# Performance work log

Hardware: AMD Instinct MI355X
Metric: run time of the kernel (lower is better)

The kernel has to match this reference:

```python
"""Hybrid bidirectional encoder block: parallel gated merge of a short gated convolution
mixer and a bidirectional gated DeltaNet linear-attention mixer, with adaLN conditioning.

Inputs:
  x            (BATCH, SEQ, D_MODEL)      residual stream
  c            (BATCH, D_MODEL)           per-sequence conditioning vector
  per-layer parameters stacked on a leading DEPTH axis
Output:
  y            (BATCH, SEQ, D_MODEL)      final-RMSNormed residual stream
"""
import jax, jax.numpy as jnp
from jax import lax
import numpy as np

D_MODEL = 1024
BATCH = 2
SEQ = 8192
DEPTH = 1

D_CONV = D_MODEL
CONV_A_WIDTH = 3
GDN_HEADS = D_MODEL // 128
HEAD_K = 128
HEAD_V = 128
KEY_DIM = GDN_HEADS * HEAD_K
VAL_DIM = GDN_HEADS * HEAD_V
CONV_QKV_WIDTH = 5
N_DIR = 2
CHUNK = 64
NORM_EPS = 1e-6
L2_EPS = 1e-6
SPLITS = (D_CONV, D_CONV, D_CONV, D_CONV,
          KEY_DIM, KEY_DIM, VAL_DIM, VAL_DIM,
          N_DIR * GDN_HEADS, N_DIR * GDN_HEADS,
          D_MODEL, D_MODEL)
N_IN = sum(SPLITS)


def rmsnorm(x, w):
    xf = x.astype(jnp.float32)
    y = xf * lax.rsqrt(jnp.mean(xf * xf, axis=-1, keepdims=True) + NORM_EPS)
    return (y * w.astype(jnp.float32)).astype(x.dtype)


def l2norm(x):
    return x * lax.rsqrt(jnp.sum(x * x, axis=-1, keepdims=True) + L2_EPS)


def dwconv_centred(x, w):
    k = w.shape[0]
    return lax.conv_general_dilated(
        x, w[:, None, :].astype(x.dtype), window_strides=(1,),
        padding=[(k // 2, k // 2)], dimension_numbers=('NWC', 'WIO', 'NWC'),
        feature_group_count=x.shape[-1])


def gated_delta_chunked(q, k, v, g, beta):
    """Gated delta rule S_t = a_t S_{t-1}(I - b_t k_t k_t^T) + b_t v_t k_t^T, o_t = S_t q_t.
    q, k: (B, H, S, dk) l2-normalised; v: (B, H, S, dv); g: (B, H, S) log-decay; beta: (B, H, S).
    Returns (B, H, S, dv). All float32."""
    bsz, nh, slen, dk = q.shape
    dv = v.shape[-1]
    nc = slen // CHUNK
    q = q * (dk ** -0.5)
    q = q.reshape(bsz, nh, nc, CHUNK, dk)
    k = k.reshape(bsz, nh, nc, CHUNK, dk)
    v = v.reshape(bsz, nh, nc, CHUNK, dv)
    beta = beta.reshape(bsz, nh, nc, CHUNK)
    g = jnp.cumsum(g.reshape(bsz, nh, nc, CHUNK), axis=-1)
    idx = jnp.arange(CHUNK)
    incl = idx[:, None] >= idx[None, :]
    strict = idx[:, None] > idx[None, :]
    diff = g[..., :, None] - g[..., None, :]
    decay = jnp.where(incl, jnp.exp(jnp.where(incl, diff, 0.0)), 0.0)
    kk = jnp.einsum('bhnid,bhnjd->bhnij', k, k)
    lower = jnp.where(strict, beta[..., :, None] * kk * decay, 0.0)
    eye = jnp.eye(CHUNK, dtype=q.dtype)
    tmat = lax.linalg.triangular_solve(eye + lower, jnp.broadcast_to(eye, lower.shape),
                                       left_side=True, lower=True, unit_diagonal=True)
    eg = jnp.exp(g)
    u = jnp.einsum('bhnij,bhnjd->bhnid', tmat, v * beta[..., None])
    w = jnp.einsum('bhnij,bhnjd->bhnid', tmat, k * (beta * eg)[..., None])
    a_qk = jnp.einsum('bhnid,bhnjd->bhnij', q, k) * decay
    q_dec = q * eg[..., None]
    g_last = g[..., -1]
    k_dec = k * jnp.exp(g_last[..., None] - g)[..., None]
    gl = jnp.exp(g_last)
    xs = tuple(jnp.moveaxis(t, 2, 0) for t in (q_dec, k_dec, u, w, a_qk, gl))

    def step(state, inp):
        qd, kd, uu, ww, aqk, gll = inp
        v_new = uu - jnp.einsum('bhcd,bhde->bhce', ww, state)
        o = jnp.einsum('bhcd,bhde->bhce', qd, state) + jnp.einsum('bhij,bhje->bhie', aqk, v_new)
        state = state * gll[..., None, None] + jnp.einsum('bhcd,bhce->bhde', kd, v_new)
        return state, o

    state0 = jnp.zeros((bsz, nh, dk, dv), jnp.float32)
    _, o = lax.scan(step, state0, xs)
    return jnp.moveaxis(o, 0, 2).reshape(bsz, nh, slen, dv)


def setup_inputs(seed: int = 0) -> dict:
    key = jax.random.key(seed)
    ks = jax.random.split(key, 16)
    f32 = jnp.float32
    x = jax.random.normal(ks[0], (BATCH, SEQ, D_MODEL), f32)
    c = jax.random.normal(ks[1], (BATCH, D_MODEL), f32)
    w_ada = jax.random.normal(ks[2], (DEPTH, D_MODEL, 3 * D_MODEL), f32) * D_MODEL ** -0.5
    b_ada = jax.random.normal(ks[3], (DEPTH, 3 * D_MODEL), f32) * 0.02
    norm_w = 1.0 + 0.01 * jax.random.normal(ks[4], (DEPTH, D_MODEL), f32)
    w_in = jax.random.normal(ks[5], (DEPTH, D_MODEL, N_IN), f32) * D_MODEL ** -0.5
    conv_a_w = jax.random.normal(ks[6], (DEPTH, CONV_A_WIDTH, D_CONV), f32) * CONV_A_WIDTH ** -0.5
    conv_qkv_w = jax.random.normal(ks[7], (DEPTH, CONV_QKV_WIDTH, 2 * KEY_DIM + VAL_DIM), f32) * CONV_QKV_WIDTH ** -0.5
    a_log = jnp.log(jax.random.uniform(ks[8], (DEPTH, N_DIR, GDN_HEADS), f32, 1.0, 16.0))
    dt = jnp.exp(jax.random.uniform(ks[9], (DEPTH, N_DIR, GDN_HEADS), f32,
                                    float(np.log(1e-3)), float(np.log(1e-1))))
    dt_bias = dt + jnp.log(-jnp.expm1(-dt))
    gdn_norm_w = 1.0 + 0.01 * jax.random.normal(ks[10], (DEPTH, HEAD_V), f32)
    w_pa = jax.random.normal(ks[11], (DEPTH, D_CONV, D_MODEL), f32) * D_CONV ** -0.5
    w_pb = jax.random.normal(ks[12], (DEPTH, VAL_DIM, D_MODEL), f32) * VAL_DIM ** -0.5
    w_o = jax.random.normal(ks[13], (DEPTH, D_MODEL, D_MODEL), f32) * D_MODEL ** -0.5
    final_norm_w = 1.0 + 0.01 * jax.random.normal(ks[14], (D_MODEL,), f32)
    return {"x": x, "c": c, "w_ada": w_ada, "b_ada": b_ada, "norm_w": norm_w, "w_in": w_in,
            "conv_a_w": conv_a_w, "conv_qkv_w": conv_qkv_w, "a_log": a_log, "dt_bias": dt_bias,
            "gdn_norm_w": gdn_norm_w, "w_pa": w_pa, "w_pb": w_pb, "w_o": w_o,
            "final_norm_w": final_norm_w}


def reference(x, c, w_ada, b_ada, norm_w, w_in, conv_a_w, conv_qkv_w, a_log, dt_bias,
              gdn_norm_w, w_pa, w_pb, w_o, final_norm_w):
    bsz, slen, _ = x.shape
    dt_ = x.dtype
    split_pts = [int(p) for p in np.cumsum(SPLITS)[:-1]]
    for l in range(DEPTH):
        mod = jax.nn.silu(c) @ w_ada[l] + b_ada[l]
        shift, scale, gate = jnp.split(mod, 3, axis=-1)
        h = rmsnorm(x, norm_w[l]) * (1.0 + scale[:, None, :]) + shift[:, None, :]

        proj = h @ w_in[l]
        (a_bg, a_cg, a_x, a_z, q, k, v, z_b, a_raw, b_raw,
         gate_a_raw, gate_b_raw) = jnp.split(proj, split_pts, axis=-1)

        ya = a_cg * dwconv_centred(a_bg * a_x, conv_a_w[l])
        ya = ya * jax.nn.silu(a_z)
        ya = ya @ w_pa[l]

        qkv = jax.nn.silu(dwconv_centred(jnp.concatenate([q, k, v], axis=-1), conv_qkv_w[l]))
        q, k, v = jnp.split(qkv, [KEY_DIM, 2 * KEY_DIM], axis=-1)
        q = l2norm(q.astype(jnp.float32).reshape(bsz, slen, GDN_HEADS, HEAD_K))
        k = l2norm(k.astype(jnp.float32).reshape(bsz, slen, GDN_HEADS, HEAD_K))
        v = v.astype(jnp.float32).reshape(bsz, slen, GDN_HEADS, HEAD_V)
        a_raw = a_raw.astype(jnp.float32).reshape(bsz, slen, N_DIR, GDN_HEADS)
        b_raw = b_raw.astype(jnp.float32).reshape(bsz, slen, N_DIR, GDN_HEADS)
        g = -jnp.exp(a_log[l].astype(jnp.float32)) * jax.nn.softplus(a_raw + dt_bias[l].astype(jnp.float32))
        beta = jax.nn.sigmoid(b_raw)
        q2 = jnp.concatenate([q, jnp.flip(q, 1)], axis=2)
        k2 = jnp.concatenate([k, jnp.flip(k, 1)], axis=2)
        v2 = jnp.concatenate([v, jnp.flip(v, 1)], axis=2)
        g2 = jnp.concatenate([g[:, :, 0], jnp.flip(g[:, :, 1], 1)], axis=2)
        b2 = jnp.concatenate([beta[:, :, 0], jnp.flip(beta[:, :, 1], 1)], axis=2)
        o = gated_delta_chunked(jnp.swapaxes(q2, 1, 2), jnp.swapaxes(k2, 1, 2),
                                jnp.swapaxes(v2, 1, 2), jnp.swapaxes(g2, 1, 2),
                                jnp.swapaxes(b2, 1, 2))
        o = o[:, :GDN_HEADS] + jnp.flip(o[:, GDN_HEADS:], axis=2)
        o = jnp.swapaxes(o, 1, 2)
        o = o * lax.rsqrt(jnp.mean(o * o, axis=-1, keepdims=True) + NORM_EPS) * gdn_norm_w[l].astype(jnp.float32)
        z = z_b.astype(jnp.float32).reshape(bsz, slen, GDN_HEADS, HEAD_V)
        yb = (o * jax.nn.silu(z)).reshape(bsz, slen, VAL_DIM).astype(dt_)
        yb = yb @ w_pb[l]

        merged = jax.nn.sigmoid(gate_a_raw) * ya + jax.nn.sigmoid(gate_b_raw) * yb
        x = x + gate[:, None, :] * (merged @ w_o[l])
    return rmsnorm(x, final_norm_w)
```

## Files before the change

kernel.hip:

```cpp
#include <hip/hip_runtime.h>
#include <hip/hip_cooperative_groups.h>
#include <cstdio>
#include <cstdint>
namespace cg = cooperative_groups;

#define DI __device__ __forceinline__
#define PG8_LAS __attribute__((address_space(3)))
typedef unsigned short bf16_t;
typedef short bf16x8 __attribute__((ext_vector_type(8)));
typedef float f32x4 __attribute__((ext_vector_type(4)));
typedef float f32x2 __attribute__((ext_vector_type(2)));
typedef unsigned u32x4 __attribute__((ext_vector_type(4)));
typedef unsigned u32x2 __attribute__((ext_vector_type(2)));

namespace pg8 {
constexpr int BM = 256, BK = 64, HALF = 128, HTB = HALF * BK * 2, STAGE_BYTES = 8 * HTB, NXCD = 8, WGM = 8;
__host__ __device__ __forceinline__ int lds_byte(int r, int c) { const int st = (r >> 4) * 2 + (c >> 5), rr = r & 15, cc = c & 31, ob = rr * 64 + cc * 2; return st * 1024 + (ob ^ (((ob >> 9) & 1) << 5)); }
__host__ __device__ __forceinline__ void stage_rc(int b, int& R, int& C) { const int st = b / 1024, sb = b % 1024, swz = sb ^ (((sb >> 9) & 1) << 5); R = (st >> 1) * 16 + swz / 64; C = (st & 1) * 32 + (swz % 64) / 2; }
__host__ __device__ __forceinline__ int perm32(int rho) { const int n = rho >> 4, i = rho & 15; return 8 * (i >> 2) + 4 * n + (i & 3); }
struct Unit { int pm, pn; };
struct Gemm { const bf16_t* A; const bf16_t* Bt; int M, N, K; };
struct StaticOrder {
    int nM, nN, nwg, G, c;
    __host__ __device__ void init(int M, int N, int G_, int c_) { nM = M / BM; nN = N / BM; nwg = nM * nN; G = G_; c = c_; }
// ... 144 lines not shown
DI float bf_lo(unsigned u) { return __uint_as_float(u << 16); }
DI float bf_hi(unsigned u) { return __uint_as_float(u & 0xffff0000u); }
DI float bf1(bf16_t u) { return __uint_as_float(((unsigned)u) << 16); }
DI float sigmoidf_(float x) { return __builtin_amdgcn_rcpf(1.0f + __expf(-x)); }
DI float siluf_(float x) { return x * __builtin_amdgcn_rcpf(1.0f + __expf(-x)); }
DI float softplusf_(float x) { return fmaxf(x, 0.f) + log1pf(__expf(-fabsf(x))); }
#define DPP_F(v, ctrl) __builtin_bit_cast(float, __builtin_amdgcn_mov_dpp(__builtin_bit_cast(int, (v)), (ctrl), 0xF, 0xF, true))
DI float row16_sum(float v) {
    v += DPP_F(v, 0xB1);
    v += DPP_F(v, 0x4E);
    v += DPP_F(v, 0x141);
    v += DPP_F(v, 0x140);
    return v;
}
DI float wave_sum(float v) {
    v = row16_sum(v);
    return __builtin_bit_cast(float, __builtin_amdgcn_readlane(__builtin_bit_cast(int, v), 0)) + __builtin_bit_cast(float, __builtin_amdgcn_readlane(__builtin_bit_cast(int, v), 16))
         + __builtin_bit_cast(float, __builtin_amdgcn_readlane(__builtin_bit_cast(int, v), 32)) + __builtin_bit_cast(float, __builtin_amdgcn_readlane(__builtin_bit_cast(int, v), 48));
}
DI int permpos(int dk) { const int loc = dk & 31; return (dk & ~31) + 8 * ((loc >> 2) & 3) + 4 * (loc >> 4) + (loc & 3); }
DI int win_src_col(int d) {
    if (d < 2048) { const int i = d >> 8, w = d & 255; return w < 128 ? (128 * i + w) : (2048 + 128 * i + (w - 128)); }
    if (d < 4096) { const int i = (d - 2048) >> 8, w = d & 255; return w < 128 ? (1024 + 128 * i + w) : (3072 + 128 * i + (w - 128)); }
    if (d < 5120) return 8224 + (d - 4096);
    if (d < 6144) return 9248 + (d - 5120);
    if (d < 7168) return 7168 + (d - 6144);
    if (d < 10240) return 4096 + (d - 7168);
    if (d < 10272) return 8192 + (d - 10240);
    return -1;
}

struct EpiA {
    static constexpr bool PERM = true, AFTER_DRAIN = false;
    bf16_t *PR, *SG;
    DI void operator()(const f32x4 (&acc)[2][2][4][2], const pg8::Unit& u, int wr, int wc, int fr, int fq) const {
        const int row0 = u.pm * 256 + wr * 64 + fr, pn = u.pn;
        if (pn < 16) {
            bf16_t* O = PR + (size_t)(pn >> 3) * (UNIT / 2) + (size_t)(128 * (pn & 7) + 32 * wc + 8 * fq);
#pragma unroll
            for (int ai = 0; ai < 2; ++ai)
#pragma unroll
                for (int m = 0; m < 4; ++m) {
                    float o[8];
#pragma unroll
                    for (int n = 0; n < 2; ++n)
#pragma unroll
                        for (int j = 0; j < 4; ++j) { const float a = acc[ai][0][m][n][j], b = acc[ai][1][m][n][j]; o[4 * n + j] = pn < 8 ? a * b : a * siluf_(b); }
                    u32x4 w; w.x = cvt_pk_bf16(o[0], o[1]); w.y = cvt_pk_bf16(o[2], o[3]); w.z = cvt_pk_bf16(o[4], o[5]); w.w = cvt_pk_bf16(o[6], o[7]);
                    store_wt16(O + (size_t)(row0 + ai * 128 + m * 16) * D, w);
                }
        } else {
            const int g = (pn - 16) >> 2;
            bf16_t* O = SG + (size_t)g * (UNIT / 2) + (size_t)(256 * ((pn - 16) & 3) + 32 * wc + 8 * fq);
#pragma unroll
            for (int ai = 0; ai < 2; ++ai)
#pragma unroll
                for (int m = 0; m < 4; ++m)
#pragma unroll
                    for (int bj = 0; bj < 2; ++bj) {
                        float o[8];
#pragma unroll
                        for (int n = 0; n < 2; ++n)
#pragma unroll
                            for (int j = 0; j < 4; ++j) { const float a = acc[ai][bj][m][n][j]; o[4 * n + j] = g == 2 ? siluf_(a) : sigmoidf_(a); }
                        u32x4 w; w.x = cvt_pk_bf16(o[0], o[1]); w.y = cvt_pk_bf16(o[2], o[3]); w.z = cvt_pk_bf16(o[4], o[5]); w.w = cvt_pk_bf16(o[6], o[7]);
                        store_wt16(O + (size_t)(row0 + ai * 128 + m * 16) * D + bj * 128, w);
                    }
        }
    }
};
struct EpiB {
    static constexpr bool PERM = true, AFTER_DRAIN = false;
    bf16_t* QKV;
    DI void operator()(const f32x4 (&acc)[2][2][4][2], const pg8::Unit& u, int wr, int wc, int fr, int fq) const {
        const int row0 = u.pm * 256 + wr * 64 + fr, pn = u.pn;
        bf16_t* O = QKV + (size_t)(pn >> 2) * (UNIT / 2) + (size_t)(256 * (pn & 3) + 32 * wc + 8 * fq);
#pragma unroll
        for (int ai = 0; ai < 2; ++ai)
#pragma unroll
            for (int m = 0; m < 4; ++m)
#pragma unroll
                for (int bj = 0; bj < 2; ++bj) {
                    const f32x4 v0 = acc[ai][bj][m][0], v1 = acc[ai][bj][m][1];
                    u32x4 w; w.x = cvt_pk_bf16(v0[0], v0[1]); w.y = cvt_pk_bf16(v0[2], v0[3]); w.z = cvt_pk_bf16(v1[0], v1[1]); w.w = cvt_pk_bf16(v1[2], v1[3]);
                    store_wt16(O + (size_t)(row0 + ai * 128 + m * 16) * D + bj * 128, w);
                }
    }
};
struct EpiYa {
    static constexpr bool PERM = true, AFTER_DRAIN = false;
    bf16_t* SGA;
    DI void operator()(const f32x4 (&acc)[2][2][4][2], const pg8::Unit& u, int wr, int wc, int fr, int fq) const {
        const int row0 = u.pm * 256 + wr * 64 + fr; bf16_t* O = SGA + (size_t)(256 * u.pn + 32 * wc + 8 * fq);
#pragma unroll
        for (int ai = 0; ai < 2; ++ai)
#pragma unroll
            for (int m = 0; m < 4; ++m)
#pragma unroll
                for (int bj = 0; bj < 2; ++bj) {
                    u32x4* p = (u32x4*)(O + (size_t)(row0 + ai * 128 + m * 16) * D + bj * 128);
                    const u32x4 s = *p; const f32x4 v0 = acc[ai][bj][m][0], v1 = acc[ai][bj][m][1];
                    u32x4 w; w.x = cvt_pk_bf16(bf_lo(s.x) * v0[0], bf_hi(s.x) * v0[1]); w.y = cvt_pk_bf16(bf_lo(s.y) * v0[2], bf_hi(s.y) * v0[3]);
                    w.z = cvt_pk_bf16(bf_lo(s.z) * v1[0], bf_hi(s.z) * v1[1]); w.w = cvt_pk_bf16(bf_lo(s.w) * v1[2], bf_hi(s.w) * v1[3]);
                    *p = w;
                }
    }
};
struct EpiYb {
    static constexpr bool PERM = true, AFTER_DRAIN = false;
    bf16_t* MA; const bf16_t* SGB;
    DI void operator()(const f32x4 (&acc)[2][2][4][2], const pg8::Unit& u, int wr, int wc, int fr, int fq) const {
        const int row0 = u.pm * 256 + wr * 64 + fr; const size_t c0 = (size_t)(256 * u.pn + 32 * wc + 8 * fq);
#pragma unroll
        for (int ai = 0; ai < 2; ++ai)
#pragma unroll
            for (int m = 0; m < 4; ++m)
#pragma unroll
                for (int bj = 0; bj < 2; ++bj) {
                    const size_t off = (size_t)(row0 + ai * 128 + m * 16) * D + bj * 128 + c0;
                    u32x4* p = (u32x4*)(MA + off); const u32x4 a = *p; const u32x4 s = *(const u32x4*)(SGB + off);
                    const f32x4 v0 = acc[ai][bj][m][0], v1 = acc[ai][bj][m][1];
                    u32x4 w; w.x = cvt_pk_bf16(bf_lo(a.x) + bf_lo(s.x) * v0[0], bf_hi(a.x) + bf_hi(s.x) * v0[1]); w.y = cvt_pk_bf16(bf_lo(a.y) + bf_lo(s.y) * v0[2], bf_hi(a.y) + bf_hi(s.y) * v0[3]);
                    w.z = cvt_pk_bf16(bf_lo(a.z) + bf_lo(s.z) * v1[0], bf_hi(a.z) + bf_hi(s.z) * v1[1]); w.w = cvt_pk_bf16(bf_lo(a.w) + bf_lo(s.w) * v1[2], bf_hi(a.w) + bf_hi(s.w) * v1[3]);
                    store_wt16(p, w);
                }
    }
};
struct EpiOut {
    static constexpr bool PERM = true, AFTER_DRAIN = false;
    const float* X; const float* GATE; float* XN;
    DI void operator()(const f32x4 (&acc)[2][2][4][2], const pg8::Unit& u, int wr, int wc, int fr, int fq) const {
        const int row0 = u.pm * 256 + wr * 64 + fr; const int c0 = 256 * u.pn + 32 * wc + 8 * fq;
        const float* gp = GATE + (size_t)((u.pm * 256) / SEQ) * D + c0;
        f32x4 gt[2][2];
#pragma unroll
        for (int bj = 0; bj < 2; ++bj) { gt[bj][0] = *(const f32x4*)(gp + bj * 128); gt[bj][1] = *(const f32x4*)(gp + bj * 128 + 4); }
#pragma unroll
        for (int ai = 0; ai < 2; ++ai)
#pragma unroll
            for (int m = 0; m < 4; ++m)
#pragma unroll
                for (int bj = 0; bj < 2; ++bj) {
                    const size_t off = (size_t)(row0 + ai * 128 + m * 16) * D + bj * 128 + c0;
                    const f32x4 x0 = *(const f32x4*)(X + off), x1 = *(const f32x4*)(X + off + 4);
                    *(f32x4*)(XN + off) = x0 + gt[bj][0] * acc[ai][bj][m][0]; *(f32x4*)(XN + off + 4) = x1 + gt[bj][1] * acc[ai][bj][m][1];
                }
    }
};

constexpr size_t WS_PCNT = 255 * MiB + 336 * 1024;
constexpr size_t WS_PSS = 255 * MiB + 512 * 1024;
constexpr size_t WS_PCNT3 = 255 * MiB + 368 * 1024;
constexpr size_t WS_PCNT4 = 255 * MiB + 384 * 1024;
constexpr size_t WS_PCNT2 = 255 * MiB + 352 * 1024;
struct EpiOutFused {
    static constexpr bool PERM = true, AFTER_DRAIN = true;
    const float* X; const float* GATE; const float* FW; float* OUT; float* PSS; unsigned* PCNT;
    DI void operator()(const f32x4 (&)[2][2][4][2], const pg8::Unit&, int, int, int, int) const {}
    DI void fused(f32x4 (&acc)[2][2][4][2], const pg8::Unit& u, int wr, int wc, int fr, int fq, PG8_LAS unsigned char* lds, int wid, int lane) const {
        PG8_LAS float* P = (PG8_LAS float*)lds;
        PG8_LAS float* S = (PG8_LAS float*)(lds + 4096);
        const int row0 = u.pm * 256 + wr * 64 + fr; const int c0 = 256 * u.pn + 32 * wc + 8 * fq;
        const float* gp = GATE + (size_t)((u.pm * 256) / SEQ) * D + c0;
        f32x4 gt[2][2];
#pragma unroll
        for (int bj = 0; bj < 2; ++bj) { gt[bj][0] = *(const f32x4*)(gp + bj * 128); gt[bj][1] = *(const f32x4*)(gp + bj * 128 + 4); }
#pragma unroll
        for (int ai = 0; ai < 2; ++ai)
#pragma unroll
            for (int m = 0; m < 4; ++m) {
                float s = 0.f;
#pragma unroll
                for (int bj = 0; bj < 2; ++bj) {
                    const size_t off = (size_t)(row0 + ai * 128 + m * 16) * D + bj * 128 + c0;
                    const f32x4 v0 = __builtin_nontemporal_load((const f32x4*)(X + off)) + gt[bj][0] * acc[ai][bj][m][0], v1 = __builtin_nontemporal_load((const f32x4*)(X + off + 4)) + gt[bj][1] * acc[ai][bj][m][1];
                    acc[ai][bj][m][0] = v0; acc[ai][bj][m][1] = v1;
                    s += (v0[0] * v0[0] + v0[1] * v0[1]) + (v0[2] * v0[2] + v0[3] * v0[3]) + (v1[0] * v1[0] + v1[1] * v1[1]) + (v1[2] * v1[2] + v1[3] * v1[3]);
                }
                s += __shfl_xor(s, 16); s += __shfl_xor(s, 32);
                if (fq == 0) P[(ai * 128 + wr * 64 + m * 16 + fr) * 4 + wc] = s;
                if (m & 1) __builtin_amdgcn_sched_barrier(0);
            }
        asm volatile("s_waitcnt lgkmcnt(0)" ::: "memory"); __builtin_amdgcn_s_barrier(); asm volatile("" ::: "memory");
        const int row = wid * 32 + (lane & 31);
        if (lane < 32) {
            const float t = (P[row * 4 + 0] + P[row * 4 + 1]) + (P[row * 4 + 2] + P[row * 4 + 3]);
            __hip_atomic_store(PSS + (size_t)(u.pm * 256 + row) * 4 + u.pn, t, __ATOMIC_RELAXED, __HIP_MEMORY_SCOPE_AGENT);
        }
        asm volatile("s_waitcnt vmcnt(0)" ::: "memory");
        if (lane == 0) __hip_atomic_fetch_add(PCNT + 64 * u.pm, 1u, __ATOMIC_RELAXED, __HIP_MEMORY_SCOPE_AGENT);
        if (wid == 0) {
            unsigned sp = 0;
            while ((unsigned)__builtin_amdgcn_readfirstlane(__hip_atomic_load(PCNT + 64 * u.pm, __ATOMIC_RELAXED, __HIP_MEMORY_SCOPE_AGENT)) < 32u) { __builtin_amdgcn_s_sleep(2); if (++sp > (1u << 22)) break; }
            __builtin_amdgcn_fence(__ATOMIC_ACQUIRE, "agent");
        }
        asm volatile("s_waitcnt vmcnt(0) lgkmcnt(0)" ::: "memory"); __builtin_amdgcn_s_barrier(); asm volatile("" ::: "memory");
        if (lane < 32) {
            const float* ps = PSS + (size_t)(u.pm * 256 + row) * 4; float t = 0.f;
#pragma unroll
            for (int k = 0; k < 4; ++k) t += __hip_atomic_load(ps + k, __ATOMIC_RELAXED, __HIP_MEMORY_SCOPE_AGENT);
            S[row] = rsqrtf(t * (1.f / D) + NORM_EPS);
        }
        asm volatile("s_waitcnt vmcnt(0) lgkmcnt(0)" ::: "memory"); __builtin_amdgcn_s_barrier(); asm volatile("" ::: "memory");
        f32x4 fw[2][2];
#pragma unroll
        for (int bj = 0; bj < 2; ++bj) { fw[bj][0] = *(const f32x4*)(FW + c0 + bj * 128); fw[bj][1] = *(const f32x4*)(FW + c0 + bj * 128 + 4); }
#pragma unroll
        for (int ai = 0; ai < 2; ++ai)
#pragma unroll
            for (int m = 0; m < 4; ++m) {
                const float rs = S[ai * 128 + wr * 64 + m * 16 + fr];
#pragma unroll
                for (int bj = 0; bj < 2; ++bj) {
                    const size_t off = (size_t)(row0 + ai * 128 + m * 16) * D + bj * 128 + c0;
                    __builtin_nontemporal_store(acc[ai][bj][m][0] * rs * fw[bj][0], (f32x4*)(OUT + off)); __builtin_nontemporal_store(acc[ai][bj][m][1] * rs * fw[bj][1], (f32x4*)(OUT + off + 4));
                }
            }
    }
};

struct TwoGemmOrder {
    pg8::StaticOrder so;
    DI bool next(int i, pg8::Unit& u) const { if (i >= 2) return false; if (!so.next(0, u)) return false; if (i == 1) { u.pm += 256; u.pn += 4; } return true; }
    DI void a_ready(const pg8::Unit&) const {}
    DI void done(const pg8::Unit&) const {}
};
struct EpiYaYb {
    static constexpr bool PERM = true, AFTER_DRAIN = false;
    bf16_t* MA; const bf16_t* SGB;
    DI void operator()(const f32x4 (&acc)[2][2][4][2], const pg8::Unit& u, int wr, int wc, int fr, int fq) const {
        if (u.pn < 4) { EpiYa e{MA}; e(acc, u, wr, wc, fr, fq); }
        else { EpiYb e{MA, SGB}; pg8::Unit v; v.pm = u.pm - 256; v.pn = u.pn - 4; e(acc, v, wr, wc, fr, fq); }
    }
};

DI void p0_transpose_item(const float* W, int N, bf16_t* WT, int rg, int kg, int lane, bool is_win) {
    const int d = rg * 64 + lane; const int s = is_win ? win_src_col(d) : d; const int k0 = kg * 64;
    bf16_t* o = WT + (size_t)d * D + k0;
    if (s < 0) {
#pragma unroll
        for (int kk = 0; kk < 8; ++kk) *(u32x4*)(o + 8 * kk) = (u32x4){0u, 0u, 0u, 0u};
        return;
    }
    const float* w = W + (size_t)k0 * N + s;
    float v[64];
#pragma unroll
    for (int j = 0; j < 64; ++j) v[j] = __builtin_nontemporal_load(w + (size_t)j * N);
#pragma unroll
    for (int kk = 0; kk < 8; ++kk) {
        u32x4 p; p.x = cvt_pk_bf16(v[8 * kk], v[8 * kk + 1]); p.y = cvt_pk_bf16(v[8 * kk + 2], v[8 * kk + 3]); p.z = cvt_pk_bf16(v[8 * kk + 4], v[8 * kk + 5]); p.w = cvt_pk_bf16(v[8 * kk + 6], v[8 * kk + 7]);
        *(u32x4*)(o + 8 * kk) = p;
    }
}
DI void phase0(const Params& p, int gw, int NGW, int lane) {
    unsigned char* ws = p.ws;
    constexpr int I_WIN = (NPAD / 64) * 16, I_SQ = 16 * 16, I_MOD = 48 * 8, NITEMS = I_WIN + 3 * I_SQ + I_MOD;
    for (int it = gw; it < NITEMS; it += NGW) {
        int r = it;
        if (r < I_WIN) { p0_transpose_item(p.in[5], NIN, (bf16_t*)(ws + WS_WIN), r >> 4, r & 15, lane, true); continue; } r -= I_WIN;
        if (r < I_SQ) { p0_transpose_item(p.in[11], D, (bf16_t*)(ws + WS_WPA), r >> 4, r & 15, lane, false); continue; } r -= I_SQ;
        if (r < I_SQ) { p0_transpose_item(p.in[12], D, (bf16_t*)(ws + WS_WPB), r >> 4, r & 15, lane, false); continue; } r -= I_SQ;
        if (r < I_SQ) { p0_transpose_item(p.in[13], D, (bf16_t*)(ws + WS_WO), r >> 4, r & 15, lane, false); continue; } r -= I_SQ;
        const int cgp = r >> 3, ks = r & 7; const float* c = p.in[1]; const float* wa = p.in[2] + (size_t)(ks * 128) * 3072 + cgp * 64 + lane;
        float a0 = 0.f, a1 = 0.f;
#pragma unroll
        for (int k0 = 0; k0 < 128; k0 += 32) {
            float wv[32];
#pragma unroll
            for (int k = 0; k < 32; ++k) wv[k] = __builtin_nontemporal_load(wa + (size_t)(k0 + k) * 3072);
#pragma unroll
            for (int k = 0; k < 32; ++k) { a0 += siluf_(c[ks * 128 + k0 + k]) * wv[k]; a1 += siluf_(c[D + ks * 128 + k0 + k]) * wv[k]; }
        }
        float* mp = (float*)(ws + WS_MODP) + (size_t)ks * 2 * 3072 + cgp * 64 + lane;
        mp[0] = a0; mp[3072] = a1;
    }
}
DI void phase1(const Params& p, float* ldsf, int gw, int NGW, int lane, int tid, int row_base) {
    const float* modp = (const float*)(p.ws + WS_MODP); const float* b_ada = p.in[3]; const float* nw = p.in[4];
    float* s_tab = ldsf;
    float* a_tab = ldsf + 2048;
    for (int idx = tid; idx < 2 * 2048; idx += NTHREADS) {
        const int b = idx >> 11, j = idx & 2047; float s = b_ada[j];
#pragma unroll
        for (int q = 0; q < 8; ++q) s += modp[(size_t)q * 2 * 3072 + b * 3072 + j];
        if (j < 1024) s_tab[b * 1024 + j] = s; else a_tab[b * 1024 + j - 1024] = nw[j - 1024] * (1.f + s);
    }
    if (blockIdx.x == 0) {
        float* modf = (float*)(p.ws + WS_MODF);
        for (int idx = tid; idx < 2 * 1024; idx += NTHREADS) {
            const int b = idx >> 10, j = idx & 1023; float s = b_ada[2048 + j];
#pragma unroll
            for (int q = 0; q < 8; ++q) s += modp[(size_t)q * 2 * 3072 + b * 3072 + 2048 + j];
            modf[b * 1024 + j] = s;
        }
    }
    __syncthreads();
    bf16_t* H = (bf16_t*)(p.ws + 0 * UNIT);
    const bool pmode = row_base >= 0; const int pw = (tid >> 6) * 8;
    for (int m0 = pmode ? row_base + pw : gw; pmode ? (m0 < row_base + pw + 8) : (m0 < M); m0 += pmode ? 2 : 2 * NGW) {
        const int m1 = pmode ? m0 + 1 : (m0 + NGW < M ? m0 + NGW : m0);
        f32x4 v[2][4]; float s[2] = {0.f, 0.f};
#pragma unroll
        for (int u = 0; u < 2; ++u) { const f32x4* xr = (const f32x4*)(p.in[0] + (size_t)(u ? m1 : m0) * D) + lane;
#pragma unroll
            for (int j = 0; j < 4; ++j) v[u][j] = __builtin_nontemporal_load(xr + 64 * j); }
#pragma unroll
// ... 495 lines not shown
#pragma unroll
                    for (int r = 0; r < 4; ++r) __builtin_nontemporal_store((bf16_t)(cvt_pk_bf16(Oa[mt][r], 0.f) & 0xffffu), O + (rowbase + 16 * mt + 4 * q + r) * D + h * 128 + 16 * slice + il);
            }
            if (n < 128) {
                PG8_LAS unsigned char* L = lds + (n & 1) * SC_BUF;
                bf16x8 Qf[4][4], Sb[4]; f32x4 EG[4];
#pragma unroll
                for (int ks = 0; ks < 4; ++ks) Sb[ks] = *(PG8_LAS bf16x8*)(lds + SC_SB + (n & 1) * 4096 + (ks * 64 + lane) * 16);
#pragma unroll
                for (int mt = 0; mt < 4; ++mt) {
#pragma unroll
                    for (int ks = 0; ks < 4; ++ks) Qf[mt][ks] = *(PG8_LAS bf16x8*)(L + SC_Q + (16 * mt + il) * 256 + (((4 * ks + q) ^ il) << 4));
                    EG[mt] = *(PG8_LAS f32x4*)(L + SC_C + (16 * mt + 4 * q) * 4);
#pragma unroll
                    for (int ks2 = 0; ks2 < 2; ++ks2) Af[mt][ks2] = *(PG8_LAS bf16x8*)(L + SC_A + ((mt * 2 + ks2) * 64 + lane) * 16); }
                f32x4 QS[4];
#pragma unroll
                for (int mt = 0; mt < 4; ++mt) QS[mt] = (f32x4){0.f, 0.f, 0.f, 0.f};
#pragma unroll
                for (int ks = 0; ks < 4; ++ks)
#pragma unroll
                    for (int mt = 0; mt < 4; ++mt) QS[mt] = MFMA16(Qf[mt][ks], Sb[ks], QS[mt]);
#pragma unroll
                for (int mt = 0; mt < 4; ++mt) Oa[mt] = EG[mt] * QS[mt];
                SC_BAR();
            }
        }
    }
}


typedef const __attribute__((address_space(4))) Params* kparams_t;
#if defined(__HIP_DEVICE_COMPILE__)
DI Params load_params() { kparams_t pp = (kparams_t)__builtin_amdgcn_kernarg_segment_ptr(); asm volatile("" : "+s"(pp)); return *pp; }
#else
DI Params load_params() { return Params{}; }
#endif
#define PP() load_params()
#define XB_TMO      128
#define XB_XCNT(j)  (256  + 64 * (j))
#define XB_XSUB(j)  (1280 + 64 * (j))
#define XB_XGEN(j)  (2304 + 64 * (j))
#define XB_TOP      3328
#define XB_TOPGEN   3392
#define XCD_BAR_WORDS 3456
#define XB_SPIN_CAP (1u << 18)
#define LAS __attribute__((address_space(3)))

__device__ __forceinline__ unsigned xb_ld(unsigned* p)              { return __hip_atomic_load(p, __ATOMIC_RELAXED, __HIP_MEMORY_SCOPE_AGENT); }
__device__ __forceinline__ unsigned xb_add(unsigned* p, unsigned v) { return __hip_atomic_fetch_add(p, v, __ATOMIC_RELAXED, __HIP_MEMORY_SCOPE_AGENT); }
__device__ __forceinline__ unsigned xb_xcc_id() { return (unsigned)__builtin_amdgcn_s_getreg((3 << 11) | 20) & 0xFu; }
#define XB_SPIN(cond, bar) do { unsigned _sp = 0; while (cond) { __builtin_amdgcn_s_sleep(1); \
    if ((++_sp & 255u) == 0u) { if (xb_ld(&(bar)[XB_TMO])) break; if (_sp > XB_SPIN_CAP) { atomicAdd(&(bar)[XB_TMO], 1u); break; } } } } while (0)

struct XcdBarrier {
    unsigned* bar; unsigned x;
    volatile LAS unsigned* st;
};

__device__ __forceinline__ XcdBarrier xcd_barrier_post(unsigned* bar, volatile LAS unsigned* st) {
    XcdBarrier b; b.bar = bar; b.x = xb_xcc_id(); b.st = st;
    if (threadIdx.x == 0) (void)xb_add(&bar[XB_XCNT(b.x)], 1u);
    return b;
}
__device__ __forceinline__ void xcd_barrier_complete(unsigned* bar, unsigned x, unsigned& nloc, unsigned& nx) {
    const unsigned G = gridDim.x * gridDim.y * gridDim.z;
    unsigned sum, cnt, mine, sp = 0u;
    for (;;) {
        sum = 0u; cnt = 0u; mine = 0u;
#pragma unroll
        for (unsigned j = 0; j < 16; ++j) { const unsigned c = xb_ld(&bar[XB_XCNT(j)]); sum += c; cnt += (c > 0u) ? 1u : 0u; mine = (j == x) ? c : mine; }
        if (sum == G) break;
        __builtin_amdgcn_s_sleep(1);
        if ((++sp & 255u) == 0u) { if (xb_ld(&bar[XB_TMO])) break; if (sp > XB_SPIN_CAP) { atomicAdd(&bar[XB_TMO], 1u); break; } }
    }
    nloc = mine > 0u ? mine : 1u; nx = cnt > 0u ? cnt : 1u;
}

__device__ __forceinline__ void xcd_barrier(const XcdBarrier& b) {
    asm volatile("s_waitcnt vmcnt(0)" ::: "memory");
    __syncthreads();
    if (threadIdx.x == 0) {
        unsigned* bar = b.bar;
        __builtin_amdgcn_s_waitcnt(0);
        unsigned nloc = b.st[0], nx = b.st[1];
        if (nloc == 0u) { xcd_barrier_complete(bar, b.x, nloc, nx); b.st[0] = nloc; b.st[1] = nx; }
        const unsigned old = xb_add(&bar[XB_XSUB(b.x)], 1u);
        const unsigned gen = old / nloc;
        if (old + 1u == (gen + 1u) * nloc) {
            __builtin_amdgcn_fence(__ATOMIC_RELEASE, "agent");
            asm volatile("s_waitcnt vmcnt(0)" ::: "memory");
            const unsigned og = xb_add(&bar[XB_TOP], 1u);
            const unsigned tg = og / nx;
            if (og + 1u == (tg + 1u) * nx) xb_add(&bar[XB_TOPGEN], 1u);
            else XB_SPIN(xb_ld(&bar[XB_TOPGEN]) == tg, bar);
            __builtin_amdgcn_fence(__ATOMIC_ACQUIRE, "agent");
            xb_add(&bar[XB_XGEN(b.x)], 1u);
            asm volatile("s_waitcnt vmcnt(0)" ::: "memory");
        } else {
            XB_SPIN(xb_ld(&bar[XB_XGEN(b.x)]) == gen, bar);
            __builtin_amdgcn_fence(__ATOMIC_ACQUIRE, "agent");
            asm volatile("s_waitcnt vmcnt(0)" ::: "memory");
        }
    }
    __syncthreads();
}


constexpr size_t WS_BAR = 255 * MiB + 320 * 1024;
DI int fresh_tid() { int t = threadIdx.x; asm volatile("" : "+v"(t)); return t; }
#define IDS const int tid = fresh_tid(), lane = tid & 63, wave = __builtin_amdgcn_readfirstlane(tid >> 6); const int G = gridDim.x, bx = blockIdx.x; \
    const int gw = bx * NWAVES + wave, NGW = G * NWAVES, gtid = bx * NTHREADS + tid, NGT = G * NTHREADS; (void)lane; (void)gw; (void)NGW; (void)gtid; (void)NGT; (void)wave;
__global__ void __launch_bounds__(NTHREADS, 2) fwd_kernel(Params p) {
    extern __shared__ __attribute__((aligned(16))) unsigned char lds[];
    cg::grid_group grid = cg::this_grid();
    PG8_LAS unsigned char* ldsl = (PG8_LAS unsigned char*)lds;
    if (threadIdx.x < 4) ((PG8_LAS unsigned*)(ldsl + (LDS_BYTES - 256)))[threadIdx.x] = 0u;
    __syncthreads();
    const XcdBarrier bar = xcd_barrier_post((unsigned*)(PP().ws + WS_BAR), (volatile PG8_LAS unsigned*)(ldsl + (LDS_BYTES - 256)));

    { IDS phase0(PP(), gw, NGW, lane); }
    if (PP().ws == nullptr) grid.sync();
    xcd_barrier(bar);
    if (gridDim.x == 256) {
        IDS
        pg8::StaticOrder S1; S1.init(M, D, G, bx); pg8::Unit u1; (void)S1.next(0, u1);
        phase1(PP(), (float*)lds, gw, NGW, lane, tid, 256 * u1.pm + 64 * u1.pn);
        unsigned* cnt = (unsigned*)(PP().ws + WS_PCNT4) + 64 * u1.pm;
        asm volatile("s_waitcnt vmcnt(0)" ::: "memory");
        __syncthreads();
        if (threadIdx.x == 0) __hip_atomic_fetch_add(cnt, 1u, __ATOMIC_RELAXED, __HIP_MEMORY_SCOPE_AGENT);
        if (threadIdx.x < 64) {
            unsigned sp = 0;
            while ((unsigned)__builtin_amdgcn_readfirstlane(__hip_atomic_load(cnt, __ATOMIC_RELAXED, __HIP_MEMORY_SCOPE_AGENT)) < 4u) { __builtin_amdgcn_s_sleep(2); if (++sp > (1u << 22)) break; }
            __builtin_amdgcn_fence(__ATOMIC_ACQUIRE, "agent");
        }
        asm volatile("s_waitcnt vmcnt(0) lgkmcnt(0)" ::: "memory");
        __syncthreads();
    } else {
        { IDS phase1(PP(), (float*)lds, gw, NGW, lane, tid, -1); }
        xcd_barrier(bar);
    }
    {
        const Params q = PP(); unsigned char* ws = q.ws; bf16_t* WIN = (bf16_t*)(ws + WS_WIN); const int G = gridDim.x, bx = blockIdx.x;
        pg8::Gemm g{(const bf16_t*)(ws + 0 * UNIT), WIN + (size_t)ROWS_A * D, M, NB_TILES * 256, D}; pg8::StaticOrder S; S.init(M, NB_TILES * 256, G, bx);
        EpiB E{(bf16_t*)(ws + 1 * UNIT)};
        pg8::gemm_phase<EpiB, pg8::StaticOrder, true, true>(ldsl, g, S, E);
    }
    if (gridDim.x == 256) {
        IDS
        pg8::StaticOrder S1; S1.init(M, D, G, bx); pg8::Unit u1; (void)S1.next(0, u1);
        if (wave < 4) ab_item(PP(), 16 * u1.pm + 4 * u1.pn + wave, lane);
    } else { IDS for (int it = gw; it < M / 16; it += NGW) ab_item(PP(), it, lane); }
    xcd_barrier(bar);
    { IDS for (int it = gw; it < 4096; it += NGW) phase3_item(PP(), it, lane); }
    xcd_barrier(bar);
    { IDS for (int it = gw; it < 4096; it += NGW) chunk_prep_item(PP(), (float*)(lds + wave * 16384), it, lane); }
    xcd_barrier(bar);
    for (int tk = blockIdx.x; tk < 256; tk += gridDim.x) { const int t2 = fresh_tid(); scan_task(PP(), ldsl, (tk & 7) + 8 * (tk >> 6), (tk >> 3) & 7, t2, __builtin_amdgcn_readfirstlane(t2 >> 6), t2 & 63); __syncthreads(); }
    xcd_barrier(bar);
    {
        const Params q = PP(); unsigned char* ws = q.ws; bf16_t* WIN = (bf16_t*)(ws + WS_WIN); const int G = gridDim.x, bx = blockIdx.x;
        pg8::Gemm g{(const bf16_t*)(ws + 0 * UNIT), WIN, M, NA_TILES * 256, D}; pg8::StaticOrder S; S.init(M, NA_TILES * 256, G, bx);
        EpiA E{(bf16_t*)(ws + 1 * UNIT), (bf16_t*)(ws + 4 * UNIT)};
        pg8::gemm_phase<EpiA, pg8::StaticOrder, true, true>(ldsl, g, S, E);
    }
    if (gridDim.x == 256) {
        IDS
        pg8::StaticOrder S7; S7.init(M, D, G, bx); pg8::Unit u7; (void)S7.next(0, u7);
        unsigned* cntA = (unsigned*)(PP().ws + WS_PCNT3);
        asm volatile("s_waitcnt vmcnt(0)" ::: "memory");
        __syncthreads();
        if (threadIdx.x == 0) __hip_atomic_fetch_add(cntA + 64 * u7.pm, 1u, __ATOMIC_RELAXED, __HIP_MEMORY_SCOPE_AGENT);
        if (threadIdx.x < 64) {
            const int plo = u7.pm > 0 ? u7.pm - 1 : 0, phi = u7.pm < 63 ? u7.pm + 1 : 63;
            for (int pp = plo; pp <= phi; ++pp) { unsigned sp = 0;
                while ((unsigned)__builtin_amdgcn_readfirstlane(__hip_atomic_load(cntA + 64 * pp, __ATOMIC_RELAXED, __HIP_MEMORY_SCOPE_AGENT)) < 4u) { __builtin_amdgcn_s_sleep(2); if (++sp > (1u << 22)) break; } }
            __builtin_amdgcn_fence(__ATOMIC_ACQUIRE, "agent");
        }
        asm volatile("s_waitcnt vmcnt(0) lgkmcnt(0)" ::: "memory");
        __syncthreads();
        phase7_panel(PP(), u7.pm, u7.pn, tid, lane, wave);
    } else {
        xcd_barrier(bar);
        { IDS phase7(PP(), gw, NGW, lane, gtid, NGT); }
    }
    xcd_barrier(bar);
    if (gridDim.x == 256) {
        const Params q = PP(); unsigned char* ws = q.ws; const int G = gridDim.x, bx = blockIdx.x;
        static_assert(6 * UNIT - 2 * UNIT == (size_t)256 * 256 * D * 2 && WS_WPB - WS_WPA == (size_t)4 * 256 * D * 2, "TwoGemmOrder address arithmetic");
        TwoGemmOrder S; S.so.init(M, D, G, bx);
        pg8::Gemm g{(const bf16_t*)(ws + 2 * UNIT), (const bf16_t*)(ws + WS_WPA), M, D, D}; EpiYaYb E{(bf16_t*)(ws + 4 * UNIT), (const bf16_t*)(ws + 5 * UNIT)};
        pg8::gemm_phase<EpiYaYb, TwoGemmOrder, true, true>(ldsl, g, S, E);
    } else {
        const Params q = PP(); unsigned char* ws = q.ws; const int G = gridDim.x, bx = blockIdx.x;
        pg8::StaticOrder S; S.init(M, D, G, bx);
        { pg8::Gemm g{(const bf16_t*)(ws + 2 * UNIT), (const bf16_t*)(ws + WS_WPA), M, D, D}; EpiYa E{(bf16_t*)(ws + 4 * UNIT)};
          pg8::gemm_phase<EpiYa, pg8::StaticOrder, true, true>(ldsl, g, S, E); }
        { pg8::Gemm g{(const bf16_t*)(ws + 6 * UNIT), (const bf16_t*)(ws + WS_WPB), M, D, D}; EpiYb E{(bf16_t*)(ws + 4 * UNIT), (const bf16_t*)(ws + 5 * UNIT)};
          pg8::gemm_phase<EpiYb, pg8::StaticOrder, true, true>(ldsl, g, S, E); }
    }
    if (gridDim.x == 256) {
        pg8::StaticOrder S; S.init(M, D, (int)gridDim.x, (int)blockIdx.x); pg8::Unit u; (void)S.next(0, u);
        unsigned* cnt = (unsigned*)(PP().ws + WS_PCNT2) + 64 * u.pm;
        asm volatile("s_waitcnt vmcnt(0)" ::: "memory");
        __syncthreads();
        if (threadIdx.x == 0) __hip_atomic_fetch_add(cnt, 1u, __ATOMIC_RELAXED, __HIP_MEMORY_SCOPE_AGENT);
        if (threadIdx.x < 64) {
            unsigned sp = 0;
            while ((unsigned)__builtin_amdgcn_readfirstlane(__hip_atomic_load(cnt, __ATOMIC_RELAXED, __HIP_MEMORY_SCOPE_AGENT)) < 4u) { __builtin_amdgcn_s_sleep(2); if (++sp > (1u << 22)) break; }
            __builtin_amdgcn_fence(__ATOMIC_ACQUIRE, "agent");
        }
        asm volatile("s_waitcnt vmcnt(0) lgkmcnt(0)" ::: "memory");
        __syncthreads();
    } else {
        xcd_barrier(bar);
    }
    if (gridDim.x == 256) {
        const Params q = PP(); unsigned char* ws = q.ws; const int G = gridDim.x, bx = blockIdx.x;
        pg8::Gemm g{(const bf16_t*)(ws + 4 * UNIT), (const bf16_t*)(ws + WS_WO), M, D, D}; pg8::StaticOrder S; S.init(M, D, G, bx);
        EpiOutFused E{q.in[0], (const float*)(ws + WS_MODF), q.in[14], q.out, (float*)(ws + WS_PSS), (unsigned*)(ws + WS_PCNT)};
        pg8::gemm_phase<EpiOutFused, pg8::StaticOrder, true, true>(ldsl, g, S, E);
    } else {
        {
            const Params q = PP(); unsigned char* ws = q.ws; const int G = gridDim.x, bx = blockIdx.x;
            pg8::Gemm g{(const bf16_t*)(ws + 4 * UNIT), (const bf16_t*)(ws + WS_WO), M, D, D}; pg8::StaticOrder S; S.init(M, D, G, bx);
            EpiOut E{q.in[0], (const float*)(ws + WS_MODF), (float*)(ws + 0 * UNIT)};
            pg8::gemm_phase<EpiOut, pg8::StaticOrder, true, true>(ldsl, g, S, E);
        }
        xcd_barrier(bar);
        { IDS phase10(PP(), gw, NGW, lane); }
    }
}

extern "C" void kernel_launch(void* const* d_in, const int* in_sizes, int n_in, void* d_out, int out_size, void* d_ws, size_t ws_size, hipStream_t stream) {
    static int grid = 0;
    if (grid == 0) {
        int dev = 0, cus = 0, per_cu = 0;
        if (n_in != 15 || out_size != M * D || ws_size < 256 * MiB) { fprintf(stderr, "kernel_launch: unexpected shapes (n_in %d out %d ws %zu)\n", n_in, out_size, ws_size); grid = -1; return; }
        hipGetDevice(&dev); hipDeviceGetAttribute(&cus, hipDeviceAttributeMultiprocessorCount, dev);
        if (hipFuncSetAttribute((const void*)fwd_kernel, hipFuncAttributeMaxDynamicSharedMemorySize, LDS_BYTES) != hipSuccess) { fprintf(stderr, "kernel_launch: hipFuncSetAttribute failed\n"); grid = -1; return; }
        hipOccupancyMaxActiveBlocksPerMultiprocessor(&per_cu, (const void*)fwd_kernel, NTHREADS, LDS_BYTES);
        if (per_cu < 1) { fprintf(stderr, "kernel_launch: occupancy query says %d blocks/CU\n", per_cu); per_cu = 1; }
        (void)hipGetLastError();
        grid = cus;
    }
    if (grid < 0) return;
    if (hipMemsetAsync((char*)d_ws + WS_BAR, 0, 81920, stream) != hipSuccess) { fprintf(stderr, "kernel_launch: memset of barrier words failed\n"); return; }
    Params p{};
    for (int i = 0; i < 15; ++i) p.in[i] = (const float*)d_in[i];
    p.out = (float*)d_out; p.ws = (unsigned char*)d_ws;
    void* args[] = {&p};
    hipError_t e = hipLaunchCooperativeKernel((const void*)fwd_kernel, dim3(grid), dim3(NTHREADS), args, LDS_BYTES, stream);
    if (e != hipSuccess) fprintf(stderr, "cooperative launch failed: %s (grid %d)\n", hipGetErrorString(e), grid);
}
```

Measured before the change: 778.6 us.

## Replace grid barrier before phase3 with per-tile neighbor dependency counters

When the grid is 256 blocks, the global barrier between the ab_item phase and phase3 is replaced by per-tile atomic counters. Each block signals that its tile is done, then waits only for the adjacent row tiles and the other column tiles in its row before running its own assigned phase3 items. The aim is to cut global barrier stalls and let blocks start phase3 as soon as their local dependencies are ready. It adds spin-wait traffic, a bounded spin that could break out early, and a larger memset to clear the new counter region.

```diff
diff --git a/kernel.hip b/kernel.hip
--- a/kernel.hip
+++ b/kernel.hip
@@ -320,6 +320,7 @@
 constexpr size_t WS_PSS = 255 * MiB + 512 * 1024;
 constexpr size_t WS_PCNT3 = 255 * MiB + 368 * 1024;
 constexpr size_t WS_PCNT4 = 255 * MiB + 384 * 1024;
+constexpr size_t WS_PCNT5 = 255 * MiB + 400 * 1024;
 constexpr size_t WS_PCNT2 = 255 * MiB + 352 * 1024;
 struct EpiOutFused {
     static constexpr bool PERM = true, AFTER_DRAIN = true;
@@ -1121,8 +1122,37 @@
         pg8::StaticOrder S1; S1.init(M, D, G, bx); pg8::Unit u1; (void)S1.next(0, u1);
         if (wave < 4) ab_item(PP(), 16 * u1.pm + 4 * u1.pn + wave, lane);
     } else { IDS for (int it = gw; it < M / 16; it += NGW) ab_item(PP(), it, lane); }
-    xcd_barrier(bar);
-    { IDS for (int it = gw; it < 4096; it += NGW) phase3_item(PP(), it, lane); }
+    if (gridDim.x == 256) {
+        IDS
+        pg8::StaticOrder S3; S3.init(M, D, G, bx); pg8::Unit u3; (void)S3.next(0, u3);
+        unsigned* cnt = (unsigned*)(PP().ws + WS_PCNT5);
+        asm volatile("s_waitcnt vmcnt(0)" ::: "memory");
+        __syncthreads();
+        if (threadIdx.x == 0) __hip_atomic_fetch_add(cnt + 16 * (u3.pm * 4 + u3.pn), 1u, __ATOMIC_RELAXED, __HIP_MEMORY_SCOPE_AGENT);
+        if (threadIdx.x < 64) {
+#pragma unroll 1
+            for (int dlt = -1; dlt <= 1; dlt += 2) {
+                const int pp = u3.pm + dlt;
+                if (pp < 0 || pp > 63 || (pp >> 5) != (u3.pm >> 5)) continue;
+                unsigned sp = 0;
+                while ((unsigned)__builtin_amdgcn_readfirstlane(__hip_atomic_load(cnt + 16 * (pp * 4 + u3.pn), __ATOMIC_RELAXED, __HIP_MEMORY_SCOPE_AGENT)) < 1u) { __builtin_amdgcn_s_sleep(2); if (++sp > (1u << 22)) break; }
+            }
+#pragma unroll 1
+            for (int jj = 0; jj < 4; ++jj) {
+                unsigned sp = 0;
+                while ((unsigned)__builtin_amdgcn_readfirstlane(__hip_atomic_load(cnt + 16 * (u3.pm * 4 + jj), __ATOMIC_RELAXED, __HIP_MEMORY_SCOPE_AGENT)) < 1u) { __builtin_amdgcn_s_sleep(2); if (++sp > (1u << 22)) break; }
+            }
+            __builtin_amdgcn_fence(__ATOMIC_ACQUIRE, "agent");
+        }
+        asm volatile("s_waitcnt vmcnt(0) lgkmcnt(0)" ::: "memory");
+        __syncthreads();
+        const int b3 = u3.pm >> 5, tg = (u3.pm & 31) * 8 + wave;
+#pragma nounroll
+        for (int hh = 0; hh < 2; ++hh) { const int l2 = fresh_tid() & 63; phase3_item(PP(), ((b3 * 8 + 2 * u3.pn + hh) << 8) + tg, l2); }
+    } else {
+        xcd_barrier(bar);
+        { IDS for (int it = gw; it < 4096; it += NGW) phase3_item(PP(), it, lane); }
+    }
     xcd_barrier(bar);
     { IDS for (int it = gw; it < 4096; it += NGW) chunk_prep_item(PP(), (float*)(lds + wave * 16384), it, lane); }
     xcd_barrier(bar);
@@ -1215,7 +1245,7 @@
         grid = cus;
     }
     if (grid < 0) return;
-    if (hipMemsetAsync((char*)d_ws + WS_BAR, 0, 81920, stream) != hipSuccess) { fprintf(stderr, "kernel_launch: memset of barrier words failed\n"); return; }
+    if (hipMemsetAsync((char*)d_ws + WS_BAR, 0, 98304, stream) != hipSuccess) { fprintf(stderr, "kernel_launch: memset of barrier words failed\n"); return; }
     Params p{};
     for (int i = 0; i < 15; ++i) p.in[i] = (const float*)d_in[i];
     p.out = (float*)d_out; p.ws = (unsigned char*)d_ws;
```

New measurement: 773.8 us. No clear change (-0.6%).
